# Optimization experiments

Hardware: AMD Instinct MI355X
Metric: run time of the kernel (lower is better)

## Reference

```python
import math
import jax, jax.numpy as jnp
from jax import lax


D_MODEL = 1024
BATCH = 8
SEQ = 2048
DEPTH = 1
DEC_BATCH = 128
DEC_SEQ = 4
PAST_LEN = 16384

D_SSM = D_MODEL
SSM_HEAD_DIM = 64
SSM_HEADS = D_SSM // SSM_HEAD_DIM
SSM_GROUPS = 2
SSM_STATE = 128
SSM_CONV = 4
SSM_CHUNK = 128
D_XBC = D_SSM + 2 * SSM_GROUPS * SSM_STATE
D_POOL = D_MODEL
POOL_WINDOWS = (2, 4, 8, 16)
POOL_GROUPS = len(POOL_WINDOWS)
POOL_GROUP_DIM = D_POOL // POOL_GROUPS
POOL_HIST = max(POOL_WINDOWS) - 1
D_MIX = D_SSM + D_POOL
D_IN_PROJ = D_SSM + D_XBC + SSM_HEADS + D_POOL
N_MEM = 256
MEM_HEADS = 4
MEM_HEAD_DIM = D_MODEL // MEM_HEADS
D_FF = 2816
FFN_CONV = 3
EPS = 1e-6


def rmsnorm(x, g):
    xf = x.astype(jnp.float32)
    y = xf * lax.rsqrt(jnp.mean(xf * xf, axis=-1, keepdims=True) + EPS)
    return (y * g.astype(jnp.float32)).astype(x.dtype)


def gated_group_rmsnorm(y, z, g):
    shp = y.shape
    t = (y * jax.nn.silu(z)).astype(jnp.float32).reshape(shp[:-1] + (SSM_GROUPS, shp[-1] // SSM_GROUPS))
    t = t * lax.rsqrt(jnp.mean(t * t, axis=-1, keepdims=True) + EPS)
    return (t.reshape(shp) * g.astype(jnp.float32)).astype(y.dtype)


def causal_dwconv(prev, x, w, b):
    width = w.shape[0]
    seqlen = x.shape[1]
    ext = jnp.concatenate([prev, x], axis=1)
    y = b + sum(ext[:, k:k + seqlen] * w[k] for k in range(width))
    return y, ext[:, ext.shape[1] - (width - 1):]


def ssd_chunked(x, dt, a, b_in, c_in, h0):
    bsz, seqlen, n_heads, hd = x.shape
    n_groups, n_state = b_in.shape[2], b_in.shape[3]
    rep = n_heads // n_groups
    q = min(SSM_CHUNK, seqlen)
    nc = -(-seqlen // q)
    pad = nc * q - seqlen
    f32 = jnp.float32

    def chunked(t):
        t = jnp.pad(t.astype(f32), [(0, 0), (0, pad)] + [(0, 0)] * (t.ndim - 2))
        return t.reshape((bsz, nc, q) + t.shape[2:])

    xdt = chunked(x * dt[..., None]).reshape(bsz, nc, q, n_groups, rep, hd)
    da = chunked(dt * a).reshape(bsz, nc, q, n_groups, rep)
    bc = chunked(b_in)
    cc = chunked(c_in)
    acs = jnp.cumsum(da, axis=2)
    seg = acs[:, :, :, None] - acs[:, :, None, :]
    causal = jnp.tril(jnp.ones((q, q), dtype=bool))[None, None, :, :, None, None]
    decay = jnp.where(causal, jnp.exp(jnp.where(causal, seg, 0.0)), 0.0)
    cb = jnp.einsum('bclgn,bcsgn->bclsg', cc, bc)
    y_diag = jnp.einsum('bclsg,bclsgr,bcsgrp->bclgrp', cb, decay, xdt)
    decay_end = jnp.exp(acs[:, :, -1:] - acs)
    chunk_states = jnp.einsum('bcsgn,bcsgr,bcsgrp->bcgrpn', bc, decay_end, xdt)
    chunk_decay = jnp.exp(acs[:, :, -1])

    def step(h, inp):
        s, dcy = inp
        return h * dcy[..., None, None] + s, h

    h_init = h0.astype(f32).reshape(bsz, n_groups, rep, hd, n_state)
    h_final, h_prev = lax.scan(step, h_init, (jnp.moveaxis(chunk_states, 1, 0), jnp.moveaxis(chunk_decay, 1, 0)))
    h_prev = jnp.moveaxis(h_prev, 0, 1)
    y_off = jnp.einsum('bclgn,bcgrpn,bclgr->bclgrp', cc, h_prev, jnp.exp(acs))
    y = (y_diag + y_off).reshape(bsz, nc * q, n_heads, hd)[:, :seqlen]
    return y.astype(x.dtype), h_final.reshape(bsz, n_heads, hd, n_state).astype(h0.dtype)


def multiscale_pool(prev, v, start):
    seqlen = v.shape[1]
    ext = jnp.concatenate([prev, v], axis=1)
    cs = jnp.pad(jnp.cumsum(ext.astype(jnp.float32), axis=1), [(0, 0), (1, 0), (0, 0)])
    pos = start + jnp.arange(seqlen)
    e = POOL_HIST + 1
    outs = []
    for gi, w in enumerate(POOL_WINDOWS):
        lo, hi = gi * POOL_GROUP_DIM, (gi + 1) * POOL_GROUP_DIM
        win = cs[:, e:e + seqlen, lo:hi] - cs[:, e - w:e - w + seqlen, lo:hi]
        cnt = jnp.minimum(pos + 1, w).astype(jnp.float32)[None, :, None]
        outs.append(win / cnt)
    pooled = jnp.concatenate(outs, axis=-1) - v.astype(jnp.float32)
    return pooled.astype(v.dtype), ext[:, ext.shape[1] - POOL_HIST:]


def memory_kv(mem, norm_memkv, w_mk, w_mv):
    bsz = mem.shape[0]
    hm = rmsnorm(mem, norm_memkv)
    k = (hm @ w_mk).reshape(bsz, N_MEM, MEM_HEADS, MEM_HEAD_DIM)
    v = (hm @ w_mv).reshape(bsz, N_MEM, MEM_HEADS, MEM_HEAD_DIM)
    return k, v


def hybrid_layer(x, mem_k, mem_v, ssm_h, conv_buf, pool_buf, ffn_buf, start,
                 norm_mix, w_in, ssm_conv_w, ssm_conv_b, ssm_dt_bias, ssm_a_log, ssm_d, ssm_norm,
                 w_pool, pool_scale, w_out, norm_mem, w_mq, w_mo,
                 norm_ffn, w_up, ffn_conv_w, ffn_conv_b, w_down):
    bsz, seqlen, _ = x.shape
    f32 = jnp.float32
    h = rmsnorm(x, norm_mix)
    proj = h @ w_in
    z, xbc, dt_raw, v_pool = jnp.split(proj, [D_SSM, D_SSM + D_XBC, D_SSM + D_XBC + SSM_HEADS], axis=-1)
    xbc, conv_new = causal_dwconv(conv_buf, xbc, ssm_conv_w, ssm_conv_b)
    xbc = jax.nn.silu(xbc)
    xs, b_ssm, c_ssm = jnp.split(xbc, [D_SSM, D_SSM + SSM_GROUPS * SSM_STATE], axis=-1)
    xs = xs.reshape(bsz, seqlen, SSM_HEADS, SSM_HEAD_DIM)
    dt = jax.nn.softplus((dt_raw + ssm_dt_bias).astype(f32))
    a = -jnp.exp(ssm_a_log.astype(f32))
    y, ssm_new = ssd_chunked(xs, dt, a,
                             b_ssm.reshape(bsz, seqlen, SSM_GROUPS, SSM_STATE),
                             c_ssm.reshape(bsz, seqlen, SSM_GROUPS, SSM_STATE), ssm_h)
    y = y + xs * ssm_d[:, None]
    y = gated_group_rmsnorm(y.reshape(bsz, seqlen, D_SSM), z, ssm_norm)
    pooled, pool_new = multiscale_pool(pool_buf, v_pool, start)
    pooled = jnp.einsum('blgc,gcd->blgd', pooled.reshape(bsz, seqlen, POOL_GROUPS, POOL_GROUP_DIM), w_pool)
    pooled = pooled.reshape(bsz, seqlen, D_POOL) * pool_scale
    x = x + jnp.concatenate([y, pooled], axis=-1) @ w_out
    h = rmsnorm(x, norm_mem)
    qm = (h @ w_mq).reshape(bsz, seqlen, MEM_HEADS, MEM_HEAD_DIM)
    s = jnp.einsum('blhd,bmhd->bhlm', qm, mem_k).astype(f32) * (MEM_HEAD_DIM ** -0.5)
    pr = jax.nn.softmax(s, axis=-1).astype(x.dtype)
    o = jnp.einsum('bhlm,bmhd->blhd', pr, mem_v).reshape(bsz, seqlen, D_MODEL)
    x = x + o @ w_mo
    h = rmsnorm(x, norm_ffn)
    u = h @ w_up
    u, ffn_new = causal_dwconv(ffn_buf, u, ffn_conv_w, ffn_conv_b)
    g, val = jnp.split(u, [D_FF], axis=-1)
    x = x + (jax.nn.silu(g) * val) @ w_down
    return x, ssm_new, conv_new, pool_new, ffn_new


def setup_inputs(seed: int = 0) -> dict:
    key = jax.random.key(seed)
    ks = iter(jax.random.split(key, 48))
    f32 = jnp.float32

    def nrm(shape, scale):
        return jax.random.normal(next(ks), shape, f32) * scale

    def gain(shape):
        return 1.0 + nrm(shape, 0.02)

    dt0 = jnp.exp(jax.random.uniform(next(ks), (DEPTH, SSM_HEADS), f32)
                  * (math.log(0.1) - math.log(0.001)) + math.log(0.001))
    dt_bias = dt0 + jnp.log(-jnp.expm1(-dt0))
    a_log = jnp.log(jax.random.uniform(next(ks), (DEPTH, SSM_HEADS), f32, 1.0, 16.0))
    return {
        'x_prompt': nrm((BATCH, SEQ, D_MODEL), 1.0),
        'x_sample': nrm((DEC_BATCH, DEC_SEQ, D_MODEL), 1.0),
        'mem_prompt': nrm((BATCH, N_MEM, D_MODEL), 1.0),
        'state_ssm': nrm((DEPTH, DEC_BATCH, SSM_HEADS, SSM_HEAD_DIM, SSM_STATE), 0.1),
        'state_ssm_conv': nrm((DEPTH, DEC_BATCH, SSM_CONV - 1, D_XBC), 1.0),
        'state_pool': nrm((DEPTH, DEC_BATCH, POOL_HIST, D_POOL), 1.0),
        'state_ffn_conv': nrm((DEPTH, DEC_BATCH, FFN_CONV - 1, 2 * D_FF), 1.0),
        'cache_mem_k': nrm((DEPTH, DEC_BATCH, N_MEM, MEM_HEADS, MEM_HEAD_DIM), 1.0),
        'cache_mem_v': nrm((DEPTH, DEC_BATCH, N_MEM, MEM_HEADS, MEM_HEAD_DIM), 1.0),
        'norm_mix': gain((DEPTH, D_MODEL)),
        'w_in': nrm((DEPTH, D_MODEL, D_IN_PROJ), D_MODEL ** -0.5),
        'ssm_conv_w': nrm((DEPTH, SSM_CONV, D_XBC), 0.5),
        'ssm_conv_b': nrm((DEPTH, D_XBC), 0.02),
        'ssm_dt_bias': dt_bias,
        'ssm_a_log': a_log,
        'ssm_d': 1.0 + nrm((DEPTH, SSM_HEADS), 0.1),
        'ssm_norm': gain((DEPTH, D_SSM)),
        'w_pool': nrm((DEPTH, POOL_GROUPS, POOL_GROUP_DIM, POOL_GROUP_DIM), POOL_GROUP_DIM ** -0.5),
        'pool_scale': 1.0 + nrm((DEPTH, D_POOL), 0.1),
        'w_out': nrm((DEPTH, D_MIX, D_MODEL), D_MIX ** -0.5),
        'norm_mem': gain((DEPTH, D_MODEL)),
        'norm_memkv': gain((DEPTH, D_MODEL)),
        'w_mq': nrm((DEPTH, D_MODEL, D_MODEL), D_MODEL ** -0.5),
        'w_mk': nrm((DEPTH, D_MODEL, D_MODEL), D_MODEL ** -0.5),
        'w_mv': nrm((DEPTH, D_MODEL, D_MODEL), D_MODEL ** -0.5),
        'w_mo': nrm((DEPTH, D_MODEL, D_MODEL), D_MODEL ** -0.5),
        'norm_ffn': gain((DEPTH, D_MODEL)),
        'w_up': nrm((DEPTH, D_MODEL, 2 * D_FF), D_MODEL ** -0.5),
        'ffn_conv_w': nrm((DEPTH, FFN_CONV, 2 * D_FF), 0.5),
        'ffn_conv_b': nrm((DEPTH, 2 * D_FF), 0.02),
        'w_down': nrm((DEPTH, D_FF, D_MODEL), D_FF ** -0.5),
        'final_norm': gain((D_MODEL,)),
    }


def reference(x_prompt, x_sample, mem_prompt, state_ssm, state_ssm_conv, state_pool, state_ffn_conv,
              cache_mem_k, cache_mem_v,
              norm_mix, w_in, ssm_conv_w, ssm_conv_b, ssm_dt_bias, ssm_a_log, ssm_d, ssm_norm,
              w_pool, pool_scale, w_out, norm_mem, norm_memkv, w_mq, w_mk, w_mv, w_mo,
              norm_ffn, w_up, ffn_conv_w, ffn_conv_b, w_down, final_norm):
    layer_params = [norm_mix, w_in, ssm_conv_w, ssm_conv_b, ssm_dt_bias, ssm_a_log, ssm_d, ssm_norm,
                    w_pool, pool_scale, w_out, norm_mem, w_mq, w_mo,
# ... rest of the reference not shown
```

## Files before the change

### kernel.hip

```cpp
#include <hip/hip_runtime.h>
#include <hip/hip_cooperative_groups.h>
#include <cstdio>
namespace cg = cooperative_groups;

typedef unsigned short bf16_t;
typedef short bf16x8 __attribute__((ext_vector_type(8)));
typedef short s16x4 __attribute__((ext_vector_type(4)));
typedef float f32x4 __attribute__((ext_vector_type(4)));
typedef unsigned u32x4 __attribute__((ext_vector_type(4)));
typedef unsigned u32x2 __attribute__((ext_vector_type(2)));
#define LDSB __attribute__((address_space(3)))

constexpr int TP = 16384, TS = 512, TT = TP + TS;
constexpr int NTHR = 512;
constexpr int LDS_BYTES = 139264 + 256;
constexpr float EPS = 1e-6f;
#ifndef PHASE_MASK
#define PHASE_MASK 0xFFFF
#endif
#ifndef REPEAT_MASK
#define REPEAT_MASK 0
#endif
#ifndef PROBE3
#define PROBE3 0
// ... 415 lines not shown
                    for (int ni = 0; ni < 4; ++ni) acc[mi][ni] = __builtin_amdgcn_mfma_f32_16x16x32_bf16(b[q][ni], a[q][mi], acc[mi][ni], 0, 0, 0);
        }
        float* red = (float*)shm_g;
#pragma unroll
        for (int mi = 0; mi < 2; ++mi)
#pragma unroll
            for (int ni = 0; ni < 4; ++ni) *(f32x4*)(red + wid * 2048 + (mi * 16 + fr) * 64 + ni * 16 + fq * 4) = acc[mi][ni];
        __syncthreads();
        {
            const int r = tid >> 4, c = (tid & 15) * 4;
            f32x4 v = *(const f32x4*)(red + r * 64 + c);
#pragma unroll
            for (int w = 1; w < 8; ++w) v += *(const f32x4*)(red + w * 2048 + r * 64 + c);
            float ss = epi_apply_rt(P, cfg.ekind, row0 + r, col0 + c, v);
            if (cfg.ekind == E_OUT || cfg.ekind == E_MO || cfg.ekind == E_DOWN) {
                ss += __shfl_xor(ss, 1); ss += __shfl_xor(ss, 2); ss += __shfl_xor(ss, 4); ss += __shfl_xor(ss, 8);
                if ((tid & 15) == 0) unsafeAtomicAdd((float*)(P->ws + (cfg.ekind == E_OUT ? W_SS1 : cfg.ekind == E_MO ? W_SS2 : W_SS3)) + row0 + r, ss);
            }
        }
        __syncthreads();
    }
}

__device__ __forceinline__ void tr_tile(const float* __restrict__ src, int ld_src, bf16_t* __restrict__ dst, int ld_dst, int k0, int n0s, int n0d, float* tile, const int tid, const float* __restrict__ gain = nullptr) {
    { const int kr = tid >> 4, nc = (tid & 15) * 4;
#pragma unroll
      for (int i = 0; i < 2; ++i) { const int k = kr + i * 32; f32x4 v = *(const f32x4*)(src + (size_t)(k0 + k) * ld_src + n0s + nc); if (gain) v *= gain[k0 + k];
          tile[k * 65 + nc + 0] = v[0]; tile[k * 65 + nc + 1] = v[1]; tile[k * 65 + nc + 2] = v[2]; tile[k * 65 + nc + 3] = v[3]; } }
    __syncthreads();
    { const int n = tid >> 3, k8 = (tid & 7) * 8; float f[8];
#pragma unroll
      for (int e = 0; e < 8; ++e) f[e] = tile[(k8 + e) * 65 + n];
      *(u32x4*)(dst + (size_t)(n0d + n) * ld_dst + k0 + k8) = pack8(f); }
    __syncthreads();
}

__device__ __forceinline__ void phase_prep(PP P, char* shm, int blk, int nblk, const int tid) {
    const int wid = tid >> 6, lane = tid & 63;
    float* tile = (float*)shm;
    float* wdt = (float*)(shm + 32768);
    for (int i = blk * NTHR + tid; i < 3 * TT; i += nblk * NTHR) ((float*)(P->ws + W_SS1))[i] = 0.f;
    for (int i = tid; i < 1024 * 16; i += NTHR) { const int k = i >> 4, hd = i & 15; wdt[hd * 1024 + k] = P->w_in[(size_t)k * 3600 + 2560 + hd]; }
    __syncthreads();
    char* ws = P->ws;
    for (int it = blk; it < TT / 8 + 2048 / 8; it += nblk) {
        const bool ismem = it >= TT / 8;
        const int row = (ismem ? it - TT / 8 : it) * 8 + wid;
        const float* xr = ismem ? P->mem_prompt + (size_t)row * 1024 : (row < TP ? P->x_prompt + (size_t)row * 1024 : P->x_sample + (size_t)(row - TP) * 1024);
        const float* gg = ismem ? P->norm_memkv : P->norm_mix;
        bf16_t* orow = (bf16_t*)(ws + (ismem ? W_HM : W_H)) + (size_t)row * 1024;
        f32x4 xv[4]; float ss = 0.f;
#pragma unroll
        for (int j = 0; j < 4; ++j) { xv[j] = *(const f32x4*)(xr + j * 256 + lane * 4); ss += xv[j][0] * xv[j][0] + xv[j][1] * xv[j][1] + xv[j][2] * xv[j][2] + xv[j][3] * xv[j][3]; }
        ss = wave_sum(ss);
        const float rstd = rsqrtf(ss * (1.0f / 1024.0f) + EPS);
#pragma unroll
        for (int j = 0; j < 4; ++j) { const f32x4 g4 = *(const f32x4*)(gg + j * 256 + lane * 4); xv[j] = xv[j] * rstd * g4;
            u32x2 o; o.x = pk2(xv[j][0], xv[j][1]); o.y = pk2(xv[j][2], xv[j][3]); *(u32x2*)(orow + j * 256 + lane * 4) = o; }
        if (!ismem) {
            float mine = 0.f;
#pragma unroll
            for (int hd = 0; hd < 16; ++hd) {
                float acc = 0.f;
#pragma unroll
                for (int j = 0; j < 4; ++j) { const f32x4 w4 = *(const f32x4*)(wdt + hd * 1024 + j * 256 + lane * 4); acc += xv[j][0] * w4[0] + xv[j][1] * w4[1] + xv[j][2] * w4[2] + xv[j][3] * w4[3]; }
                acc = wave_sum(acc);
                if (lane == hd) mine = acc;
            }
            if (lane < 16) { const float x = mine + P->dt_bias[lane]; const float ey = __expf(-fabsf(x)); const float l1p = ey < 0.03f ? ey * (1.0f - ey * (0.5f - ey * (0.33333333f - 0.25f * ey))) : __logf(1.0f + ey); const float sp = fmaxf(x, 0.f) + l1p; ((float*)(ws + W_DT))[(size_t)row * 16 + lane] = sp; }
        }
    }
    __syncthreads();
    for (int it = blk; it < 4608; it += nblk) {
        int i = it;
        if (i < 896) { const int kt = i / 56, ntl = i % 56; const int n0d = ntl * 64; const int n0s = n0d < 2560 ? n0d : n0d + 16; tr_tile(P->w_in, 3600, (bf16_t*)(ws + W_WIN), 1024, kt * 64, n0s, n0d, tile, tid); continue; }
        i -= 896;
        if (i < 64) { const int g = i >> 4, kt = (i >> 2) & 3, ntl = i & 3; tr_tile(P->w_pool + (size_t)g * 65536, 256, (bf16_t*)(ws + W_WPOOL) + (size_t)g * 65536, 256, kt * 64, ntl * 64, ntl * 64, tile, tid); continue; }
        i -= 64;
        if (i < 512) { const int kt = i >> 4, ntl = i & 15; tr_tile(P->w_out, 1024, (bf16_t*)(ws + W_WOUT), 2048, kt * 64, ntl * 64, ntl * 64, tile, tid); continue; }
        i -= 512;
        if (i < 1024) { const int wsel = i >> 8, r = i & 255, kt = r >> 4, ntl = r & 15;
            const float* src = wsel == 0 ? P->w_mq : wsel == 1 ? P->w_mk : wsel == 2 ? P->w_mv : P->w_mo;
            bf16_t* dst = (bf16_t*)(ws + (wsel == 0 ? W_WMQ : wsel == 1 ? W_WMK : wsel == 2 ? W_WMV : W_WMO));
            tr_tile(src, 1024, dst, 1024, kt * 64, ntl * 64, ntl * 64, tile, tid, wsel == 0 ? P->norm_mem : nullptr); continue; }
        i -= 1024;
        if (i < 1408) { const int kt = i / 88, ntl = i % 88; tr_tile(P->w_up, 5632, (bf16_t*)(ws + W_WUP), 1024, kt * 64, ntl * 64, ntl * 64, tile, tid, P->norm_ffn); continue; }
        i -= 1408;
        { const int kt = i >> 4, ntl = i & 15; tr_tile(P->w_down, 1024, (bf16_t*)(ws + W_WDOWN), 2816, kt * 64, ntl * 64, ntl * 64, tile, tid); }
    }
}

__device__ __forceinline__ u32x4 ld8(const bf16_t* p) { return *(const u32x4*)p; }

__device__ __forceinline__ void phase_convpool(PP P, int gtid, int nthreads) {
    char* ws = P->ws;
    const bf16_t* proj2 = (const bf16_t*)(ws + W_PROJ2);
    bf16_t* xact = (bf16_t*)(ws + W_XACT);
    bf16_t* pooled = (bf16_t*)(ws + W_POOLED);
    for (int idx = gtid; idx < 1152 * 320; idx += nthreads) {
        const int run = idx / 320, cg = idx % 320;
        const bool samp = run >= 1024;
        int t0, len, bidx, tl0;
        if (!samp) { t0 = run * 16; len = 16; bidx = t0 >> 11; tl0 = t0 & 2047; } else { bidx = run - 1024; t0 = TP + bidx * 4; len = 4; tl0 = 0; }
        if (cg < 192) {
            const int c0 = cg * 8;
            float w0[8], w1[8], w2[8], w3[8], bs[8], h0[8], h1[8], h2[8];
#pragma unroll
            for (int e = 0; e < 8; ++e) { w0[e] = P->conv_w[c0 + e]; w1[e] = P->conv_w[1536 + c0 + e]; w2[e] = P->conv_w[3072 + c0 + e]; w3[e] = P->conv_w[4608 + c0 + e]; bs[e] = P->conv_b[c0 + e]; }
            if (samp) {
#pragma unroll
                for (int e = 0; e < 8; ++e) { h0[e] = P->state_conv[(size_t)(bidx * 3 + 0) * 1536 + c0 + e]; h1[e] = P->state_conv[(size_t)(bidx * 3 + 1) * 1536 + c0 + e]; h2[e] = P->state_conv[(size_t)(bidx * 3 + 2) * 1536 + c0 + e]; }
// ... 75 lines not shown
                        for (int e = 0; e < 8; ++e) o[e] = v[e]; }
                }
            }
        }
    }
}

constexpr int CS_STR = 136;
constexpr int X_STR = 40;
__device__ __forceinline__ s16x4 tr_read(const bf16_t* p) { return __builtin_bit_cast(s16x4, __builtin_amdgcn_ds_read_tr16_b64_v4i16((LDSB s16x4*)p)); }

#define LDS_BARRIER() asm volatile("s_waitcnt lgkmcnt(0)\n\ts_barrier" ::: "memory")
__device__ __forceinline__ void ssd_prompt(PP P, int item, char* shm, const int tid) {
    const int w = tid >> 6, lane = tid & 63, fr = lane & 15, fq = lane >> 4;
    const int b = item >> 5, hd = (item >> 1) & 15, ph = item & 1, g = hd >> 3;
    const float a = -expf(P->a_log[hd]);
    const float Dh = P->ssm_d[hd];
    char* ws = P->ws;
    const bf16_t* xact = (const bf16_t*)(ws + W_XACT);
    const float* dtb = (const float*)(ws + W_DT);
    bf16_t* ybuf = (bf16_t*)(ws + W_Y);
    bf16_t* Cs = (bf16_t*)(shm);
    bf16_t* Bs = (bf16_t*)(shm + 34816);
    bf16_t* Gs = (bf16_t*)(shm + 69632);
    bf16_t* Xd = (bf16_t*)(shm + 104448);
    bf16_t* X2 = (bf16_t*)(shm + 104448 + 10240);
    bf16_t* Hs = (bf16_t*)(shm + 124928);
    float* acs = (float*)(shm + 133632);
    float* dts = (float*)(shm + 134144);
    f32x4 Hacc[2];
    Hacc[0] = (f32x4){0.f, 0.f, 0.f, 0.f}; Hacc[1] = (f32x4){0.f, 0.f, 0.f, 0.f};
    const int q4 = fr >> 2, p4 = fr & 3;
    u32x4 pc[4], pb[4], px; float pd0, pd1;
    const int ls = tid >> 4, ln8 = (tid & 15) * 8;
    const int xs = tid >> 2, xp8 = (tid & 3) * 8;
#define SSD_PREFETCH(cc) do { const int _t0 = b * 2048 + (cc) * 128; \
        _Pragma("unroll") for (int i = 0; i < 4; ++i) { const bf16_t* src = xact + (size_t)(_t0 + ls + i * 32) * 1536 + g * 128 + ln8; pc[i] = *(const u32x4*)(src + 1280); pb[i] = *(const u32x4*)(src + 1024); } \
        px = *(const u32x4*)(xact + (size_t)(_t0 + xs) * 1536 + hd * 64 + ph * 32 + xp8); \
        pd0 = dtb[(size_t)(_t0 + 2 * lane) * 16 + hd]; pd1 = dtb[(size_t)(_t0 + 2 * lane + 1) * 16 + hd]; } while (0)
    SSD_PREFETCH(0);
    for (int c = 0; c < 16; ++c) {
        const int t0 = b * 2048 + c * 128;
        if (w == 0) {
            const float d0 = pd0, d1 = pd1;
            const float s = (d0 + d1) * a; float v = s;
#pragma unroll
            for (int off = 1; off < 64; off <<= 1) { const float t = __shfl_up(v, off); if (lane >= off) v += t; }
            const float excl = v - s;
            acs[2 * lane] = excl + d0 * a; acs[2 * lane + 1] = v; dts[2 * lane] = d0; dts[2 * lane + 1] = d1;
        }
#pragma unroll
        for (int pt = 0; pt < 2; ++pt)
#pragma unroll
            for (int j = 0; j < 4; ++j) Hs[(pt * 16 + fq * 4 + j) * CS_STR + w * 16 + fr] = f2bf(Hacc[pt][j]);
#pragma unroll
        for (int i = 0; i < 4; ++i) { *(u32x4*)(Cs + (ls + i * 32) * CS_STR + ln8) = pc[i]; *(u32x4*)(Bs + (ls + i * 32) * CS_STR + ln8) = pb[i]; }
        LDS_BARRIER();
        {
            float x[8], xa[8], xb[8]; unpack8(px, x);
            const float dtv = dts[xs], dec = __expf(acs[127] - acs[xs]) * dtv;
#pragma unroll
            for (int e = 0; e < 8; ++e) { xa[e] = x[e] * dtv; xb[e] = x[e] * dec; }
            *(u32x4*)(Xd + xs * X_STR + xp8) = pack8(xa);
            *(u32x4*)(X2 + xs * X_STR + xp8) = pack8(xb);
        }
        if (c < 15) SSD_PREFETCH(c + 1);
        bf16x8 Cf[4];
#pragma unroll
        for (int kk = 0; kk < 4; ++kk) Cf[kk] = *(const bf16x8*)(Cs + (w * 16 + fr) * CS_STR + kk * 32 + fq * 8);
        const int nst = (w | 1) + 1;
#pragma unroll
        for (int st = 0; st < 8; ++st) {
            if (st < nst) {
                f32x4 ga = (f32x4){0.f, 0.f, 0.f, 0.f};
#pragma unroll
                for (int kk = 0; kk < 4; ++kk) { const bf16x8 Bf = *(const bf16x8*)(Bs + (st * 16 + fr) * CS_STR + kk * 32 + fq * 8); ga = __builtin_amdgcn_mfma_f32_16x16x32_bf16(Cf[kk], Bf, ga, 0, 0, 0); }
                const int s = st * 16 + fr; const float as = acs[s];
#pragma unroll
                for (int j = 0; j < 4; ++j) { const int l = w * 16 + fq * 4 + j; const float val = (s <= l) ? ga[j] * __expf(acs[l] - as) : 0.f; Gs[l * CS_STR + s] = f2bf(val); }
            }
        }
        LDS_BARRIER();
        {
            f32x4 Yd[2], Yo[2];
            Yd[0] = Yd[1] = Yo[0] = Yo[1] = (f32x4){0.f, 0.f, 0.f, 0.f};
            const int nkk = (w >> 1) + 1;
#pragma unroll
            for (int kk = 0; kk < 4; ++kk) {
                if (kk < nkk) {
                    const bf16x8 Gf = *(const bf16x8*)(Gs + (w * 16 + fr) * CS_STR + kk * 32 + fq * 8);
#pragma unroll
                    for (int pt = 0; pt < 2; ++pt) {
                        const bf16_t* base = Xd + (kk * 32 + fq * 8 + q4) * X_STR + pt * 16 + p4 * 4;
                        bf16x8 Xf; Xf.lo = tr_read(base); Xf.hi = tr_read(base + 4 * X_STR);
                        Yd[pt] = __builtin_amdgcn_mfma_f32_16x16x32_bf16(Gf, Xf, Yd[pt], 0, 0, 0);
                    }
                }
            }
#pragma unroll
            for (int kk = 0; kk < 4; ++kk)
#pragma unroll
                for (int pt = 0; pt < 2; ++pt) { const bf16x8 Hf = *(const bf16x8*)(Hs + (pt * 16 + fr) * CS_STR + kk * 32 + fq * 8); Yo[pt] = __builtin_amdgcn_mfma_f32_16x16x32_bf16(Cf[kk], Hf, Yo[pt], 0, 0, 0); }
#pragma unroll
            for (int j = 0; j < 4; ++j) {
                const int l = w * 16 + fq * 4 + j; const float el = __expf(acs[l]); const float rdt = Dh / dts[l];
#pragma unroll
                for (int pt = 0; pt < 2; ++pt) {
                    const int pl = pt * 16 + fr;
                    const float xr = bf2f(Xd[l * X_STR + pl]);
                    ybuf[(size_t)(t0 + l) * 1024 + hd * 64 + ph * 32 + pl] = f2bf(Yd[pt][j] + el * Yo[pt][j] + rdt * xr);
                }
            }
        }
        {
            const float dc = __expf(acs[127]);
            Hacc[0] *= dc; Hacc[1] *= dc;
#pragma unroll
            for (int kk = 0; kk < 4; ++kk) {
                const bf16_t* bb = Bs + (kk * 32 + fq * 8 + q4) * CS_STR + w * 16 + p4 * 4;
                bf16x8 Bf; Bf.lo = tr_read(bb); Bf.hi = tr_read(bb + 4 * CS_STR);
#pragma unroll
                for (int pt = 0; pt < 2; ++pt) {
                    const bf16_t* xb = X2 + (kk * 32 + fq * 8 + q4) * X_STR + pt * 16 + p4 * 4;
                    bf16x8 Xf; Xf.lo = tr_read(xb); Xf.hi = tr_read(xb + 4 * X_STR);
                    Hacc[pt] = __builtin_amdgcn_mfma_f32_16x16x32_bf16(Xf, Bf, Hacc[pt], 0, 0, 0);
                }
            }
        }
        LDS_BARRIER();
    }
#undef SSD_PREFETCH
    float* so = P->out + O_SSMP + ((size_t)(b * 16 + hd) * 64 + ph * 32) * 128;
#pragma unroll
    for (int pt = 0; pt < 2; ++pt)
// ... 47 lines not shown
              unpack8(rc[q][i][0], t8);
#pragma unroll
              for (int e = 0; e < 8; ++e) Cv[e] = t8[e];
              unpack8(rc[q][i][1], t8);
#pragma unroll
              for (int e = 0; e < 8; ++e) Cv[8 + e] = t8[e]; }
            float part = 0.f;
#pragma unroll
            for (int e = 0; e < 16; ++e) { h[e] = h[e] * dA + dx * Bv[e]; part += h[e] * Cv[e]; }
            part += __shfl_xor(part, 1); part += __shfl_xor(part, 2); part += __shfl_xor(part, 4);
            if ((tid & 7) == 0) ybuf[(size_t)t * 1024 + hd * 64 + p] = f2bf(part + Dh * xv[q][i]);
        }
        float* so = P->out + O_SSMS + sidx;
#pragma unroll
        for (int i = 0; i < 4; ++i) __builtin_nontemporal_store((f32x4){h[i * 4], h[i * 4 + 1], h[i * 4 + 2], h[i * 4 + 3]}, (f32x4*)(so + i * 4));
    }
}

__device__ __forceinline__ void phase_gatednorm(PP P, int gw, int nw, const int tid) {
    const int lane = tid & 63;
    char* ws = P->ws;
    const bf16_t* ybuf = (const bf16_t*)(ws + W_Y); const bf16_t* zbuf = (const bf16_t*)(ws + W_Z);
    bf16_t* mix = (bf16_t*)(ws + W_MIX);
    for (int row = gw; row < TT; row += nw) {
        float t[4][4]; float ss0 = 0.f, ss1 = 0.f;
#pragma unroll
        for (int j = 0; j < 4; ++j) {
            const u32x2 yv = *(const u32x2*)(ybuf + (size_t)row * 1024 + j * 256 + lane * 4);
            const u32x2 zv = *(const u32x2*)(zbuf + (size_t)row * 1024 + j * 256 + lane * 4);
            const float y0 = bflo(yv.x), y1 = bfhi(yv.x), y2 = bflo(yv.y), y3 = bfhi(yv.y);
            const float z0 = bflo(zv.x), z1 = bfhi(zv.x), z2 = bflo(zv.y), z3 = bfhi(zv.y);
            t[j][0] = y0 * silu_f(z0); t[j][1] = y1 * silu_f(z1); t[j][2] = y2 * silu_f(z2); t[j][3] = y3 * silu_f(z3);
            const float q = t[j][0] * t[j][0] + t[j][1] * t[j][1] + t[j][2] * t[j][2] + t[j][3] * t[j][3];
            if (j < 2) ss0 += q; else ss1 += q;
        }
        ss0 = wave_sum(ss0); ss1 = wave_sum(ss1);
        const float r0 = rsqrtf(ss0 * (1.0f / 512.0f) + EPS), r1 = rsqrtf(ss1 * (1.0f / 512.0f) + EPS);
#pragma unroll
        for (int j = 0; j < 4; ++j) {
            const float r = j < 2 ? r0 : r1;
            const f32x4 g4 = *(const f32x4*)(P->ssm_norm + j * 256 + lane * 4);
            u32x2 o; o.x = pk2(t[j][0] * r * g4[0], t[j][1] * r * g4[1]); o.y = pk2(t[j][2] * r * g4[2], t[j][3] * r * g4[3]);
            *(u32x2*)(mix + (size_t)row * 2048 + j * 256 + lane * 4) = o;
        }
    }
}

__device__ __forceinline__ void phase_norm(PP P, const float* gain, bool final_out, int gw, int nw, const int tid) {
    const int lane = tid & 63;
    char* ws = P->ws;
    const bf16_t* hb = (const bf16_t*)(ws + W_H);
    const float* ss3 = (const float*)(ws + W_SS3);
    for (int row0 = gw; row0 < TT; row0 += 4 * nw) {
        u32x2 xv[4][4]; float sq[4];
#pragma unroll
        for (int r = 0; r < 4; ++r) { const int row = row0 + r * nw; if (row < TT) { sq[r] = ss3[row];
#pragma unroll
            for (int j = 0; j < 4; ++j) xv[r][j] = *(const u32x2*)(hb + (size_t)row * 1024 + j * 256 + lane * 4); } }
#pragma unroll
        for (int r = 0; r < 4; ++r) { const int row = row0 + r * nw; if (row < TT) {
            const float rstd = rsqrtf(sq[r] * (1.0f / 1024.0f) + EPS);
#pragma unroll
            for (int j = 0; j < 4; ++j) {
                const f32x4 g4 = *(const f32x4*)(gain + j * 256 + lane * 4);
                const f32x4 x = (f32x4){bflo(xv[r][j].x), bfhi(xv[r][j].x), bflo(xv[r][j].y), bfhi(xv[r][j].y)};
                __builtin_nontemporal_store(x * rstd * g4, (f32x4*)(P->out + O_YP + (size_t)row * 1024 + j * 256 + lane * 4));
            }
// ... 204 lines not shown
    __syncthreads();
    for (int ph = Pin.ph_lo; ph < Pin.ph_hi; ++ph) {
        if (ph == 6 || ph == 11) continue;
        const int reps = ((REPEAT_MASK >> ph) & 1) ? 2 : 1;
        for (int rep = 0; rep < reps; ++rep) {
        if (rep > 0) xcd_barrier((unsigned*)(Pin.ws + W_BAR), bst, threadIdx.x);
        int tid = threadIdx.x, blk = blockIdx.x, nblk = gridDim.x;
        asm volatile("" : "+v"(tid));
        asm volatile("" : "+s"(blk), "+s"(nblk));
        PP P = (PP)__builtin_amdgcn_kernarg_segment_ptr();
        asm volatile("" : "+s"(P));
        const int lb = (blk & 7) * (nblk >> 3) + (blk >> 3);
        const int gtid = blk * NTHR + tid, nthreads = nblk * NTHR;
        const int gw = blk * 8 + (tid >> 6), nw = nblk * 8;
        switch (ph) {
#if PHASE_MASK & 1
        case 0: phase_prep(P, shm, blk, nblk, tid); break;
#endif
#if PHASE_MASK & 4
        case 2: phase_convpool(P, gtid, nthreads); break;
#endif
#if PHASE_MASK & 8
        case 3:
            for (int r3 = 0; r3 < (PROBE3 == 1 ? 2 : 1); ++r3) { for (int it = blk; it < 256; it += nblk) ssd_prompt(P, it, shm, tid); }
            for (int r3 = 0; r3 < (PROBE3 == 2 ? 2 : 1); ++r3) { int it = blk; for (; it + nblk < 2048; it += 2 * nblk) ssd_sample<2>(P, it, nblk, tid); for (; it < 2048; it += nblk) ssd_sample<1>(P, it, nblk, tid); }
            break;
#endif
#if PHASE_MASK & 16
        case 4: phase_gatednorm(P, gw, nw, tid); break;
#endif
#if PHASE_MASK & 64
        case 6: phase_norm(P, P->norm_mem, false, gw, nw, tid); break;
        case 11: phase_norm(P, P->norm_ffn, false, gw, nw, tid); break;
        case 15: phase_norm(P, P->final_norm, true, gw, nw, tid); break;
#endif
#if PHASE_MASK & 8192
        case 13: phase_ffnconv(P, gtid, nthreads); break;
#endif
        default: break;
        }
#if PHASE_MASK & 2
        if (ph == 1 || ph == 3 || ph == 5 || ph == 7 || ph == 8 || ph == 9 || ph == 10 || ph == 12 || ph == 14) gemm_phase(P, ph, shm, lb, blk, nblk, tid);
#endif
#if PHASE_MASK & 256
        if (ph == 9) { for (int r3 = 0; r3 < (PROBE3 == 3 ? 2 : 1); ++r3) { for (int it = blk; it < 512; it += nblk) attn_sample(P, it, shm, tid); } }
#endif
        }
        if (ph + 1 < Pin.ph_hi && ph != 8) xcd_barrier((unsigned*)(Pin.ws + W_BAR), bst, threadIdx.x);
        if (ph == 8) { asm volatile("s_waitcnt vmcnt(0)" ::: "memory"); __syncthreads(); }
        if (EXTRA_SYNCS && ph == 0) { for (int i = 0; i < EXTRA_SYNCS; ++i) xcd_barrier((unsigned*)(Pin.ws + W_BAR), bst, threadIdx.x); }
    }
}

extern "C" void kernel_launch(void* const* d_in, const int* in_sizes, int n_in, void* d_out, int out_size, void* d_ws, size_t ws_size, hipStream_t stream) {
    static int grid_blocks = 0;
    if (!grid_blocks) {
        int dev = 0, cus = 0, per_cu = 0;
        hipGetDevice(&dev);
        hipDeviceGetAttribute(&cus, hipDeviceAttributeMultiprocessorCount, dev);
        hipFuncSetAttribute((const void*)hybrid_fwd, hipFuncAttributeMaxDynamicSharedMemorySize, LDS_BYTES);
        hipOccupancyMaxActiveBlocksPerMultiprocessor(&per_cu, hybrid_fwd, NTHR, LDS_BYTES);
        if (per_cu < 1) per_cu = 1;
        grid_blocks = cus * 1;
        grid_blocks &= ~7;
        if (grid_blocks < 8) grid_blocks = 8;
    }
    Params p{};
    const float* const* in = (const float* const*)d_in;
// ... 12 lines not shown
```

Before: 1.284 ms.

## Batch prep loads, register-resident SSD G tiles, and stagger SSD/attention work across blocks

Several changes land together. The prep phase now loads four rows per wave and four transpose tiles per iteration with nontemporal loads, so more global loads are in flight per barrier. The SSD prompt kernel keeps the masked C·B^T decay matrix in registers as MFMA operands, replacing the round trip through LDS, and swaps operand order to fit. The gated-norm phase also batches four rows per wave. Odd and even blocks are staggered so SSD sample work and attention sample work overlap with other phases, at the cost of more complex scheduling and possible load imbalance.

```diff
diff --git a/kernel.hip b/kernel.hip
--- a/kernel.hip
+++ b/kernel.hip
@@ -461,71 +461,99 @@
     }
 }
 
-__device__ __forceinline__ void tr_tile(const float* __restrict__ src, int ld_src, bf16_t* __restrict__ dst, int ld_dst, int k0, int n0s, int n0d, float* tile, const int tid, const float* __restrict__ gain = nullptr) {
-    { const int kr = tid >> 4, nc = (tid & 15) * 4;
-#pragma unroll
-      for (int i = 0; i < 2; ++i) { const int k = kr + i * 32; f32x4 v = *(const f32x4*)(src + (size_t)(k0 + k) * ld_src + n0s + nc); if (gain) v *= gain[k0 + k];
-          tile[k * 65 + nc + 0] = v[0]; tile[k * 65 + nc + 1] = v[1]; tile[k * 65 + nc + 2] = v[2]; tile[k * 65 + nc + 3] = v[3]; } }
-    __syncthreads();
-    { const int n = tid >> 3, k8 = (tid & 7) * 8; float f[8];
-#pragma unroll
-      for (int e = 0; e < 8; ++e) f[e] = tile[(k8 + e) * 65 + n];
-      *(u32x4*)(dst + (size_t)(n0d + n) * ld_dst + k0 + k8) = pack8(f); }
-    __syncthreads();
+struct TrDesc { const float* src; bf16_t* dst; const float* gain; int ld_src, ld_dst, k0, n0s, n0d; };
+__device__ __forceinline__ TrDesc tr_decode(PP P, int i) {
+    char* ws = P->ws; TrDesc d; d.gain = nullptr;
+    if (i < 896) { const int kt = i / 56, ntl = i % 56; d.n0d = ntl * 64; d.n0s = d.n0d < 2560 ? d.n0d : d.n0d + 16; d.src = P->w_in; d.ld_src = 3600; d.dst = (bf16_t*)(ws + W_WIN); d.ld_dst = 1024; d.k0 = kt * 64; return d; }
+    i -= 896;
+    if (i < 64) { const int g = i >> 4, kt = (i >> 2) & 3, ntl = i & 3; d.src = P->w_pool + (size_t)g * 65536; d.ld_src = 256; d.dst = (bf16_t*)(ws + W_WPOOL) + (size_t)g * 65536; d.ld_dst = 256; d.k0 = kt * 64; d.n0s = d.n0d = ntl * 64; return d; }
+    i -= 64;
+    if (i < 512) { const int kt = i >> 4, ntl = i & 15; d.src = P->w_out; d.ld_src = 1024; d.dst = (bf16_t*)(ws + W_WOUT); d.ld_dst = 2048; d.k0 = kt * 64; d.n0s = d.n0d = ntl * 64; return d; }
+    i -= 512;
+    if (i < 1024) { const int wsel = i >> 8, r = i & 255, kt = r >> 4, ntl = r & 15;
+        d.src = wsel == 0 ? P->w_mq : wsel == 1 ? P->w_mk : wsel == 2 ? P->w_mv : P->w_mo;
+        d.dst = (bf16_t*)(ws + (wsel == 0 ? W_WMQ : wsel == 1 ? W_WMK : wsel == 2 ? W_WMV : W_WMO));
+        d.gain = wsel == 0 ? P->norm_mem : nullptr; d.ld_src = 1024; d.ld_dst = 1024; d.k0 = kt * 64; d.n0s = d.n0d = ntl * 64; return d; }
+    i -= 1024;
+    if (i < 1408) { const int kt = i / 88, ntl = i % 88; d.src = P->w_up; d.ld_src = 5632; d.dst = (bf16_t*)(ws + W_WUP); d.ld_dst = 1024; d.gain = P->norm_ffn; d.k0 = kt * 64; d.n0s = d.n0d = ntl * 64; return d; }
+    i -= 1408;
+    { const int kt = i >> 4, ntl = i & 15; d.src = P->w_down; d.ld_src = 1024; d.dst = (bf16_t*)(ws + W_WDOWN); d.ld_dst = 2816; d.k0 = kt * 64; d.n0s = d.n0d = ntl * 64; return d; }
 }
 
 __device__ __forceinline__ void phase_prep(PP P, char* shm, int blk, int nblk, const int tid) {
     const int wid = tid >> 6, lane = tid & 63;
-    float* tile = (float*)shm;
-    float* wdt = (float*)(shm + 32768);
+    float* tiles = (float*)shm;
+    float* wdt = (float*)(shm + 69632);
     for (int i = blk * NTHR + tid; i < 3 * TT; i += nblk * NTHR) ((float*)(P->ws + W_SS1))[i] = 0.f;
     for (int i = tid; i < 1024 * 16; i += NTHR) { const int k = i >> 4, hd = i & 15; wdt[hd * 1024 + k] = P->w_in[(size_t)k * 3600 + 2560 + hd]; }
     __syncthreads();
     char* ws = P->ws;
-    for (int it = blk; it < TT / 8 + 2048 / 8; it += nblk) {
-        const bool ismem = it >= TT / 8;
-        const int row = (ismem ? it - TT / 8 : it) * 8 + wid;
-        const float* xr = ismem ? P->mem_prompt + (size_t)row * 1024 : (row < TP ? P->x_prompt + (size_t)row * 1024 : P->x_sample + (size_t)(row - TP) * 1024);
+    constexpr int NGRP = (TT + 2048) / 32;
+    for (int it = blk; it < NGRP; it += nblk) {
+        const int rbase = it * 32 + wid * 4;
+        const bool ismem = rbase >= TT;
+        f32x4 xv[4][4];
+#pragma unroll
+        for (int r = 0; r < 4; ++r) {
+            const int row = (ismem ? rbase - TT : rbase) + r;
+            const float* xr = ismem ? P->mem_prompt + (size_t)row * 1024 : (row < TP ? P->x_prompt + (size_t)row * 1024 : P->x_sample + (size_t)(row - TP) * 1024);
+#pragma unroll
+            for (int j = 0; j < 4; ++j) xv[r][j] = __builtin_nontemporal_load((const f32x4*)(xr + j * 256 + lane * 4));
+        }
         const float* gg = ismem ? P->norm_memkv : P->norm_mix;
-        bf16_t* orow = (bf16_t*)(ws + (ismem ? W_HM : W_H)) + (size_t)row * 1024;
-        f32x4 xv[4]; float ss = 0.f;
-#pragma unroll
-        for (int j = 0; j < 4; ++j) { xv[j] = *(const f32x4*)(xr + j * 256 + lane * 4); ss += xv[j][0] * xv[j][0] + xv[j][1] * xv[j][1] + xv[j][2] * xv[j][2] + xv[j][3] * xv[j][3]; }
-        ss = wave_sum(ss);
-        const float rstd = rsqrtf(ss * (1.0f / 1024.0f) + EPS);
-#pragma unroll
-        for (int j = 0; j < 4; ++j) { const f32x4 g4 = *(const f32x4*)(gg + j * 256 + lane * 4); xv[j] = xv[j] * rstd * g4;
-            u32x2 o; o.x = pk2(xv[j][0], xv[j][1]); o.y = pk2(xv[j][2], xv[j][3]); *(u32x2*)(orow + j * 256 + lane * 4) = o; }
-        if (!ismem) {
-            float mine = 0.f;
-#pragma unroll
-            for (int hd = 0; hd < 16; ++hd) {
-                float acc = 0.f;
-#pragma unroll
-                for (int j = 0; j < 4; ++j) { const f32x4 w4 = *(const f32x4*)(wdt + hd * 1024 + j * 256 + lane * 4); acc += xv[j][0] * w4[0] + xv[j][1] * w4[1] + xv[j][2] * w4[2] + xv[j][3] * w4[3]; }
-                acc = wave_sum(acc);
-                if (lane == hd) mine = acc;
-            }
-            if (lane < 16) { const float x = mine + P->dt_bias[lane]; const float ey = __expf(-fabsf(x)); const float l1p = ey < 0.03f ? ey * (1.0f - ey * (0.5f - ey * (0.33333333f - 0.25f * ey))) : __logf(1.0f + ey); const float sp = fmaxf(x, 0.f) + l1p; ((float*)(ws + W_DT))[(size_t)row * 16 + lane] = sp; }
+#pragma unroll
+        for (int r = 0; r < 4; ++r) {
+            const int row = (ismem ? rbase - TT : rbase) + r;
+            bf16_t* orow = (bf16_t*)(ws + (ismem ? W_HM : W_H)) + (size_t)row * 1024;
+            float ss = 0.f;
+#pragma unroll
+            for (int j = 0; j < 4; ++j) ss += xv[r][j][0] * xv[r][j][0] + xv[r][j][1] * xv[r][j][1] + xv[r][j][2] * xv[r][j][2] + xv[r][j][3] * xv[r][j][3];
+            ss = wave_sum(ss);
+            const float rstd = rsqrtf(ss * (1.0f / 1024.0f) + EPS);
+#pragma unroll
+            for (int j = 0; j < 4; ++j) { const f32x4 g4 = *(const f32x4*)(gg + j * 256 + lane * 4); xv[r][j] = xv[r][j] * rstd * g4;
+                u32x2 o; o.x = pk2(xv[r][j][0], xv[r][j][1]); o.y = pk2(xv[r][j][2], xv[r][j][3]); *(u32x2*)(orow + j * 256 + lane * 4) = o; }
+            if (!ismem) {
+                float mine = 0.f;
+#pragma unroll
+                for (int hd = 0; hd < 16; ++hd) {
+                    float acc = 0.f;
+#pragma unroll
+                    for (int j = 0; j < 4; ++j) { const f32x4 w4 = *(const f32x4*)(wdt + hd * 1024 + j * 256 + lane * 4); acc += xv[r][j][0] * w4[0] + xv[r][j][1] * w4[1] + xv[r][j][2] * w4[2] + xv[r][j][3] * w4[3]; }
+                    acc = wave_sum(acc);
+                    if (lane == hd) mine = acc;
+                }
+                if (lane < 16) { const float x = mine + P->dt_bias[lane]; const float ey = __expf(-fabsf(x)); const float l1p = ey < 0.03f ? ey * (1.0f - ey * (0.5f - ey * (0.33333333f - 0.25f * ey))) : __logf(1.0f + ey); const float sp = fmaxf(x, 0.f) + l1p; ((float*)(ws + W_DT))[(size_t)row * 16 + lane] = sp; }
+            }
         }
     }
     __syncthreads();
-    for (int it = blk; it < 4608; it += nblk) {
-        int i = it;
-        if (i < 896) { const int kt = i / 56, ntl = i % 56; const int n0d = ntl * 64; const int n0s = n0d < 2560 ? n0d : n0d + 16; tr_tile(P->w_in, 3600, (bf16_t*)(ws + W_WIN), 1024, kt * 64, n0s, n0d, tile, tid); continue; }
-        i -= 896;
-        if (i < 64) { const int g = i >> 4, kt = (i >> 2) & 3, ntl = i & 3; tr_tile(P->w_pool + (size_t)g * 65536, 256, (bf16_t*)(ws + W_WPOOL) + (size_t)g * 65536, 256, kt * 64, ntl * 64, ntl * 64, tile, tid); continue; }
-        i -= 64;
-        if (i < 512) { const int kt = i >> 4, ntl = i & 15; tr_tile(P->w_out, 1024, (bf16_t*)(ws + W_WOUT), 2048, kt * 64, ntl * 64, ntl * 64, tile, tid); continue; }
-        i -= 512;
-        if (i < 1024) { const int wsel = i >> 8, r = i & 255, kt = r >> 4, ntl = r & 15;
-            const float* src = wsel == 0 ? P->w_mq : wsel == 1 ? P->w_mk : wsel == 2 ? P->w_mv : P->w_mo;
-            bf16_t* dst = (bf16_t*)(ws + (wsel == 0 ? W_WMQ : wsel == 1 ? W_WMK : wsel == 2 ? W_WMV : W_WMO));
-            tr_tile(src, 1024, dst, 1024, kt * 64, ntl * 64, ntl * 64, tile, tid, wsel == 0 ? P->norm_mem : nullptr); continue; }
-        i -= 1024;
-        if (i < 1408) { const int kt = i / 88, ntl = i % 88; tr_tile(P->w_up, 5632, (bf16_t*)(ws + W_WUP), 1024, kt * 64, ntl * 64, ntl * 64, tile, tid, P->norm_ffn); continue; }
-        i -= 1408;
-        { const int kt = i >> 4, ntl = i & 15; tr_tile(P->w_down, 1024, (bf16_t*)(ws + W_WDOWN), 2816, kt * 64, ntl * 64, ntl * 64, tile, tid); }
+    const int kr = tid >> 4, nc = (tid & 15) * 4, tn = tid >> 3, tk8 = (tid & 7) * 8;
+    for (int it = blk; it < 4608; it += 4 * nblk) {
+        f32x4 v[4][2];
+#pragma unroll
+        for (int q = 0; q < 4; ++q) {
+            const int i = it + q * nblk;
+            if (i < 4608) { const TrDesc d = tr_decode(P, i);
+#pragma unroll
+                for (int h = 0; h < 2; ++h) { const int k = kr + h * 32; f32x4 t = __builtin_nontemporal_load((const f32x4*)(d.src + (size_t)(d.k0 + k) * d.ld_src + d.n0s + nc)); if (d.gain) t *= d.gain[d.k0 + k]; v[q][h] = t; } }
+        }
+#pragma unroll
+        for (int q = 0; q < 4; ++q) {
+            if (it + q * nblk < 4608) { float* tile = tiles + q * (64 * 65);
+#pragma unroll
+                for (int h = 0; h < 2; ++h) { const int k = kr + h * 32; tile[k * 65 + nc + 0] = v[q][h][0]; tile[k * 65 + nc + 1] = v[q][h][1]; tile[k * 65 + nc + 2] = v[q][h][2]; tile[k * 65 + nc + 3] = v[q][h][3]; } }
+        }
+        __syncthreads();
+#pragma unroll
+        for (int q = 0; q < 4; ++q) {
+            const int i = it + q * nblk;
+            if (i < 4608) { const TrDesc d = tr_decode(P, i); const float* tile = tiles + q * (64 * 65); float f[8];
+#pragma unroll
+                for (int e2 = 0; e2 < 8; ++e2) f[e2] = tile[(tk8 + e2) * 65 + tn];
+                *(u32x4*)(d.dst + (size_t)(d.n0d + tn) * d.ld_dst + d.k0 + tk8) = pack8(f); }
+        }
+        __syncthreads();
     }
 }
 
@@ -647,12 +675,11 @@
     bf16_t* ybuf = (bf16_t*)(ws + W_Y);
     bf16_t* Cs = (bf16_t*)(shm);
     bf16_t* Bs = (bf16_t*)(shm + 34816);
-    bf16_t* Gs = (bf16_t*)(shm + 69632);
-    bf16_t* Xd = (bf16_t*)(shm + 104448);
-    bf16_t* X2 = (bf16_t*)(shm + 104448 + 10240);
-    bf16_t* Hs = (bf16_t*)(shm + 124928);
-    float* acs = (float*)(shm + 133632);
-    float* dts = (float*)(shm + 134144);
+    bf16_t* Xd = (bf16_t*)(shm + 69632);
+    bf16_t* X2 = (bf16_t*)(shm + 69632 + 10240);
+    bf16_t* Ht = (bf16_t*)(shm + 69632 + 20480);
+    float* acs = (float*)(shm + 69632 + 30720);
+    float* dts = (float*)(shm + 69632 + 31232);
     f32x4 Hacc[2];
     Hacc[0] = (f32x4){0.f, 0.f, 0.f, 0.f}; Hacc[1] = (f32x4){0.f, 0.f, 0.f, 0.f};
     const int q4 = fr >> 2, p4 = fr & 3;
@@ -675,9 +702,7 @@
             acs[2 * lane] = excl + d0 * a; acs[2 * lane + 1] = v; dts[2 * lane] = d0; dts[2 * lane + 1] = d1;
         }
 #pragma unroll
-        for (int pt = 0; pt < 2; ++pt)
-#pragma unroll
-            for (int j = 0; j < 4; ++j) Hs[(pt * 16 + fq * 4 + j) * CS_STR + w * 16 + fr] = f2bf(Hacc[pt][j]);
+        for (int pt = 0; pt < 2; ++pt) { u32x2 o; o.x = pk2(Hacc[pt][0], Hacc[pt][1]); o.y = pk2(Hacc[pt][2], Hacc[pt][3]); *(u32x2*)(Ht + (w * 16 + fr) * X_STR + pt * 16 + fq * 4) = o; }
 #pragma unroll
         for (int i = 0; i < 4; ++i) { *(u32x4*)(Cs + (ls + i * 32) * CS_STR + ln8) = pc[i]; *(u32x4*)(Bs + (ls + i * 32) * CS_STR + ln8) = pb[i]; }
         LDS_BARRIER();
@@ -693,17 +718,28 @@
         bf16x8 Cf[4];
 #pragma unroll
         for (int kk = 0; kk < 4; ++kk) Cf[kk] = *(const bf16x8*)(Cs + (w * 16 + fr) * CS_STR + kk * 32 + fq * 8);
-        const int nst = (w | 1) + 1;
-#pragma unroll
-        for (int st = 0; st < 8; ++st) {
-            if (st < nst) {
-                f32x4 ga = (f32x4){0.f, 0.f, 0.f, 0.f};
-#pragma unroll
-                for (int kk = 0; kk < 4; ++kk) { const bf16x8 Bf = *(const bf16x8*)(Bs + (st * 16 + fr) * CS_STR + kk * 32 + fq * 8); ga = __builtin_amdgcn_mfma_f32_16x16x32_bf16(Cf[kk], Bf, ga, 0, 0, 0); }
-                const int s = st * 16 + fr; const float as = acs[s];
-#pragma unroll
-                for (int j = 0; j < 4; ++j) { const int l = w * 16 + fq * 4 + j; const float val = (s <= l) ? ga[j] * __expf(acs[l] - as) : 0.f; Gs[l * CS_STR + s] = f2bf(val); }
-            }
+        const int lrow = w * 16 + fr; const float al = acs[lrow];
+        bf16x8 Gf[4];
+#pragma unroll
+        for (int kk = 0; kk < 4; ++kk) {
+            u32x2 half[2];
+#pragma unroll
+            for (int hh = 0; hh < 2; ++hh) {
+                const int st = 2 * kk + hh;
+                half[hh].x = 0u; half[hh].y = 0u;
+                if (st <= w) {
+                    f32x4 ga = (f32x4){0.f, 0.f, 0.f, 0.f};
+#pragma unroll
+                    for (int k2 = 0; k2 < 4; ++k2) { const bf16x8 Bf = *(const bf16x8*)(Bs + (st * 16 + fr) * CS_STR + k2 * 32 + fq * 8); ga = __builtin_amdgcn_mfma_f32_16x16x32_bf16(Bf, Cf[k2], ga, 0, 0, 0); }
+                    const int s0 = st * 16 + fq * 4; const f32x4 as4 = *(const f32x4*)(acs + s0);
+                    float gv[4];
+#pragma unroll
+                    for (int j = 0; j < 4; ++j) gv[j] = (s0 + j <= lrow) ? ga[j] * __expf(al - as4[j]) : 0.f;
+                    half[hh].x = pk2(gv[0], gv[1]); half[hh].y = pk2(gv[2], gv[3]);
+                }
+            }
+            u32x4 g4; g4.x = half[0].x; g4.y = half[0].y; g4.z = half[1].x; g4.w = half[1].y;
+            Gf[kk] = __builtin_bit_cast(bf16x8, g4);
         }
         LDS_BARRIER();
         {
@@ -713,28 +749,29 @@
 #pragma unroll
             for (int kk = 0; kk < 4; ++kk) {
                 if (kk < nkk) {
-                    const bf16x8 Gf = *(const bf16x8*)(Gs + (w * 16 + fr) * CS_STR + kk * 32 + fq * 8);
 #pragma unroll
                     for (int pt = 0; pt < 2; ++pt) {
-                        const bf16_t* base = Xd + (kk * 32 + fq * 8 + q4) * X_STR + pt * 16 + p4 * 4;
-                        bf16x8 Xf; Xf.lo = tr_read(base); Xf.hi = tr_read(base + 4 * X_STR);
-                        Yd[pt] = __builtin_amdgcn_mfma_f32_16x16x32_bf16(Gf, Xf, Yd[pt], 0, 0, 0);
+                        const bf16_t* base = Xd + (kk * 32 + fq * 4 + q4) * X_STR + pt * 16 + p4 * 4;
+                        bf16x8 Xf; Xf.lo = tr_read(base); Xf.hi = tr_read(base + 16 * X_STR);
+                        Yd[pt] = __builtin_amdgcn_mfma_f32_16x16x32_bf16(Xf, Gf[kk], Yd[pt], 0, 0, 0);
                     }
                 }
             }
 #pragma unroll
             for (int kk = 0; kk < 4; ++kk)
 #pragma unroll
-                for (int pt = 0; pt < 2; ++pt) { const bf16x8 Hf = *(const bf16x8*)(Hs + (pt * 16 + fr) * CS_STR + kk * 32 + fq * 8); Yo[pt] = __builtin_amdgcn_mfma_f32_16x16x32_bf16(Cf[kk], Hf, Yo[pt], 0, 0, 0); }
-#pragma unroll
-            for (int j = 0; j < 4; ++j) {
-                const int l = w * 16 + fq * 4 + j; const float el = __expf(acs[l]); const float rdt = Dh / dts[l];
-#pragma unroll
                 for (int pt = 0; pt < 2; ++pt) {
-                    const int pl = pt * 16 + fr;
-                    const float xr = bf2f(Xd[l * X_STR + pl]);
-                    ybuf[(size_t)(t0 + l) * 1024 + hd * 64 + ph * 32 + pl] = f2bf(Yd[pt][j] + el * Yo[pt][j] + rdt * xr);
+                    const bf16_t* hbp = Ht + (kk * 32 + fq * 8 + q4) * X_STR + pt * 16 + p4 * 4;
+                    bf16x8 Hf; Hf.lo = tr_read(hbp); Hf.hi = tr_read(hbp + 4 * X_STR);
+                    Yo[pt] = __builtin_amdgcn_mfma_f32_16x16x32_bf16(Hf, Cf[kk], Yo[pt], 0, 0, 0);
                 }
+            const float el = __expf(al); const float rdt = Dh / dts[lrow];
+#pragma unroll
+            for (int pt = 0; pt < 2; ++pt) {
+                const u32x2 xr = *(const u32x2*)(Xd + lrow * X_STR + pt * 16 + fq * 4);
+                const f32x4 y = Yd[pt] + el * Yo[pt] + rdt * (f32x4){bflo(xr.x), bfhi(xr.x), bflo(xr.y), bfhi(xr.y)};
+                u32x2 o; o.x = pk2(y[0], y[1]); o.y = pk2(y[2], y[3]);
+                *(u32x2*)(ybuf + (size_t)(t0 + lrow) * 1024 + hd * 64 + ph * 32 + pt * 16 + fq * 4) = o;
             }
         }
         {
@@ -828,27 +865,33 @@
     char* ws = P->ws;
     const bf16_t* ybuf = (const bf16_t*)(ws + W_Y); const bf16_t* zbuf = (const bf16_t*)(ws + W_Z);
     bf16_t* mix = (bf16_t*)(ws + W_MIX);
-    for (int row = gw; row < TT; row += nw) {
-        float t[4][4]; float ss0 = 0.f, ss1 = 0.f;
-#pragma unroll
-        for (int j = 0; j < 4; ++j) {
-            const u32x2 yv = *(const u32x2*)(ybuf + (size_t)row * 1024 + j * 256 + lane * 4);
-            const u32x2 zv = *(const u32x2*)(zbuf + (size_t)row * 1024 + j * 256 + lane * 4);
-            const float y0 = bflo(yv.x), y1 = bfhi(yv.x), y2 = bflo(yv.y), y3 = bfhi(yv.y);
-            const float z0 = bflo(zv.x), z1 = bfhi(zv.x), z2 = bflo(zv.y), z3 = bfhi(zv.y);
-            t[j][0] = y0 * silu_f(z0); t[j][1] = y1 * silu_f(z1); t[j][2] = y2 * silu_f(z2); t[j][3] = y3 * silu_f(z3);
-            const float q = t[j][0] * t[j][0] + t[j][1] * t[j][1] + t[j][2] * t[j][2] + t[j][3] * t[j][3];
-            if (j < 2) ss0 += q; else ss1 += q;
-        }
-        ss0 = wave_sum(ss0); ss1 = wave_sum(ss1);
-        const float r0 = rsqrtf(ss0 * (1.0f / 512.0f) + EPS), r1 = rsqrtf(ss1 * (1.0f / 512.0f) + EPS);
-#pragma unroll
-        for (int j = 0; j < 4; ++j) {
-            const float r = j < 2 ? r0 : r1;
-            const f32x4 g4 = *(const f32x4*)(P->ssm_norm + j * 256 + lane * 4);
-            u32x2 o; o.x = pk2(t[j][0] * r * g4[0], t[j][1] * r * g4[1]); o.y = pk2(t[j][2] * r * g4[2], t[j][3] * r * g4[3]);
-            *(u32x2*)(mix + (size_t)row * 2048 + j * 256 + lane * 4) = o;
-        }
+    for (int row0 = gw; row0 < TT; row0 += 4 * nw) {
+        u32x2 yv[4][4], zv[4][4];
+#pragma unroll
+        for (int r = 0; r < 4; ++r) { const int row = row0 + r * nw; if (row < TT) {
+#pragma unroll
+            for (int j = 0; j < 4; ++j) { yv[r][j] = *(const u32x2*)(ybuf + (size_t)row * 1024 + j * 256 + lane * 4); zv[r][j] = *(const u32x2*)(zbuf + (size_t)row * 1024 + j * 256 + lane * 4); } } }
+#pragma unroll
+        for (int r = 0; r < 4; ++r) { const int row = row0 + r * nw; if (row < TT) {
+            float t[4][4]; float ss0 = 0.f, ss1 = 0.f;
+#pragma unroll
+            for (int j = 0; j < 4; ++j) {
+                const float y0 = bflo(yv[r][j].x), y1 = bfhi(yv[r][j].x), y2 = bflo(yv[r][j].y), y3 = bfhi(yv[r][j].y);
+                const float z0 = bflo(zv[r][j].x), z1 = bfhi(zv[r][j].x), z2 = bflo(zv[r][j].y), z3 = bfhi(zv[r][j].y);
+                t[j][0] = y0 * silu_f(z0); t[j][1] = y1 * silu_f(z1); t[j][2] = y2 * silu_f(z2); t[j][3] = y3 * silu_f(z3);
+                const float q = t[j][0] * t[j][0] + t[j][1] * t[j][1] + t[j][2] * t[j][2] + t[j][3] * t[j][3];
+                if (j < 2) ss0 += q; else ss1 += q;
+            }
+            ss0 = wave_sum(ss0); ss1 = wave_sum(ss1);
+            const float r0 = rsqrtf(ss0 * (1.0f / 512.0f) + EPS), r1 = rsqrtf(ss1 * (1.0f / 512.0f) + EPS);
+#pragma unroll
+            for (int j = 0; j < 4; ++j) {
+                const float rr = j < 2 ? r0 : r1;
+                const f32x4 g4 = *(const f32x4*)(P->ssm_norm + j * 256 + lane * 4);
+                u32x2 o; o.x = pk2(t[j][0] * rr * g4[0], t[j][1] * rr * g4[1]); o.y = pk2(t[j][2] * rr * g4[2], t[j][3] * rr * g4[3]);
+                *(u32x2*)(mix + (size_t)row * 2048 + j * 256 + lane * 4) = o;
+            }
+        } }
     }
 }
 
@@ -1099,8 +1142,9 @@
 #endif
 #if PHASE_MASK & 8
         case 3:
-            for (int r3 = 0; r3 < (PROBE3 == 1 ? 2 : 1); ++r3) { for (int it = blk; it < 256; it += nblk) ssd_prompt(P, it, shm, tid); }
-            for (int r3 = 0; r3 < (PROBE3 == 2 ? 2 : 1); ++r3) { int it = blk; for (; it + nblk < 2048; it += 2 * nblk) ssd_sample<2>(P, it, nblk, tid); for (; it < 2048; it += nblk) ssd_sample<1>(P, it, nblk, tid); }
+            if (blk & 1) { int it = blk; for (; it + nblk < 2048; it += 2 * nblk) ssd_sample<2>(P, it, nblk, tid); for (; it < 2048; it += nblk) ssd_sample<1>(P, it, nblk, tid); }
+            for (int it = blk; it < 256; it += nblk) ssd_prompt(P, it, shm, tid);
+            if (!(blk & 1)) { int it = blk; for (; it + nblk < 2048; it += 2 * nblk) ssd_sample<2>(P, it, nblk, tid); for (; it < 2048; it += nblk) ssd_sample<1>(P, it, nblk, tid); }
             break;
 #endif
 #if PHASE_MASK & 16
@@ -1116,11 +1160,14 @@
 #endif
         default: break;
         }
+#if PHASE_MASK & 256
+        if (ph == 8 && (blk & 1)) { for (int it = blk; it < 512; it += nblk) attn_sample(P, it, shm, tid); __syncthreads(); }
+#endif
 #if PHASE_MASK & 2
         if (ph == 1 || ph == 3 || ph == 5 || ph == 7 || ph == 8 || ph == 9 || ph == 10 || ph == 12 || ph == 14) gemm_phase(P, ph, shm, lb, blk, nblk, tid);
 #endif
 #if PHASE_MASK & 256
-        if (ph == 9) { for (int r3 = 0; r3 < (PROBE3 == 3 ? 2 : 1); ++r3) { for (int it = blk; it < 512; it += nblk) attn_sample(P, it, shm, tid); } }
+        if (ph == 9 && !(blk & 1)) { for (int it = blk; it < 512; it += nblk) attn_sample(P, it, shm, tid); }
 #endif
         }
         if (ph + 1 < Pin.ph_hi && ph != 8) xcd_barrier((unsigned*)(Pin.ws + W_BAR), bst, threadIdx.x);
```

After: 1.262 ms. Within noise of the previous version (-1.7%).
